# Optimization experiments

Hardware: AMD Instinct MI355X
Metric: run time of the kernel (lower is better)

## Reference

```python
"""Two-layer bidirectional hybrid encoder trunk with parallel head groups.

Each layer: adaLN-modulated pre-RMSNorm -> one combined q/k/v projection whose
columns are split between two head groups:
  * 8 heads of LongNet-style dilated sliding-window attention, patterns
    (window, dilation) = (128,1), (512,4), (2048,16), offsets split evenly on both
    sides, the three pattern outputs merged per position with softmax-denominator
    weights; QK-norm + partial rotary (first quarter of head dims, theta 5e5).
  * 8 heads of 2-D neighbourhood attention over the (ROWS, 64) token grid with a
    clamped min(8,ROWS) x 16 window and a learned per-head 2-D relative bias; QK-norm.
Head outputs are concatenated and sent through one output projection, then a
gated residual. Then adaLN-modulated pre-RMSNorm -> squared-ReLU MLP -> gated residual.

Inputs: x (BATCH, SEQ, D_MODEL), c (BATCH, D_MODEL), per-layer parameters stacked
over a leading DEPTH axis. Output: (BATCH, SEQ, D_MODEL).
"""
import jax, jax.numpy as jnp
from jax import lax
import numpy as np

D_MODEL = 2048
BATCH = 4
SEQ = 8192
DEPTH = 2

HEAD_DIM = 128
N_HEADS = D_MODEL // HEAD_DIM
N_HEADS_DIL = N_HEADS // 2
N_HEADS_NA = N_HEADS - N_HEADS_DIL
ROT_DIM = HEAD_DIM // 4
ROPE_THETA = 500000.0
DIL_PATTERNS = ((128, 1), (512, 4), (2048, 16))
BAND_BLOCK = 64
GRID_W = 64
NA_ROWS_MAX = 8
NA_COLS = 16
NA_Q_COLS = 16
NA_K_COLS = 32
D_FF = 4 * D_MODEL
EPS = 1e-6
NEG_INF = -1e30
W_DIL = 3 * N_HEADS_DIL * HEAD_DIM
W_NA = 3 * N_HEADS_NA * HEAD_DIM


def rms_norm_f32(x, g):
    xf = x.astype(jnp.float32)
    y = xf * lax.rsqrt(jnp.mean(xf * xf, axis=-1, keepdims=True) + EPS)
    return y * g.astype(jnp.float32)


def partial_rope(x):
    S = x.shape[1]
    pos = jnp.arange(S, dtype=jnp.float32)
    inv_freq = ROPE_THETA ** (-jnp.arange(0, ROT_DIM, 2, dtype=jnp.float32) / ROT_DIM)
    ang = pos[:, None] * inv_freq[None, :]
    cos = jnp.cos(ang)[None, :, None, :]
    sin = jnp.sin(ang)[None, :, None, :]
    half = ROT_DIM // 2
    x1 = x[..., :half]
    x2 = x[..., half:ROT_DIM]
    return jnp.concatenate([x1 * cos - x2 * sin, x2 * cos + x1 * sin, x[..., ROT_DIM:]], axis=-1)


def dilated_window_attn(q, k, v, window, dilation):
    B, S, H, hd = q.shape
    half = window // (2 * dilation)
    L = S // dilation
    nb = -(-L // BAND_BLOCK)
    Lp = nb * BAND_BLOCK
    pad = Lp - L

    def to_res(t):
        return t.reshape(B, L, dilation, H, hd).transpose(0, 2, 3, 1, 4)

    qr = jnp.pad(to_res(q), ((0, 0), (0, 0), (0, 0), (0, pad), (0, 0)))
    qb = qr.reshape(B, dilation, H, nb, BAND_BLOCK, hd)

    def band(t):
        tp = jnp.pad(to_res(t), ((0, 0), (0, 0), (0, 0), (BAND_BLOCK, BAND_BLOCK + pad), (0, 0)))
        tp = tp.reshape(B, dilation, H, nb + 2, BAND_BLOCK, hd)
        return jnp.concatenate([tp[:, :, :, :-2], tp[:, :, :, 1:-1], tp[:, :, :, 2:]], axis=4)

    kn = band(k)
    vn = band(v)
    n_i = np.arange(nb)[:, None, None]
    q_i = np.arange(BAND_BLOCK)[None, :, None]
    k_i = np.arange(3 * BAND_BLOCK)[None, None, :]
    rel = k_i - BAND_BLOCK - q_i
    key_abs = (n_i - 1) * BAND_BLOCK + k_i
    valid = (np.abs(rel) <= half) & (key_abs >= 0) & (key_abs < L)

    s = jnp.einsum('bzhnqd,bzhnkd->bzhnqk', qb, kn)
    s = jnp.where(valid, s, NEG_INF)
    m = jnp.max(s, axis=-1)
    p = jnp.exp(s - m[..., None])
    l = jnp.sum(p, axis=-1)
    o = jnp.einsum('bzhnqk,bzhnkd->bzhnqd', p, vn) / l[..., None]

    o = o.reshape(B, dilation, H, Lp, hd)[:, :, :, :L].transpose(0, 3, 1, 2, 4).reshape(B, S, H, hd)
    m = m.reshape(B, dilation, H, Lp)[..., :L].transpose(0, 3, 1, 2).reshape(B, S, H)
    l = l.reshape(B, dilation, H, Lp)[..., :L].transpose(0, 3, 1, 2).reshape(B, S, H)
    return o, m, l


def dilated_mixer(q, k, v):
    outs = [dilated_window_attn(q, k, v, w, d) for (w, d) in DIL_PATTERNS]
    m_all = jnp.stack([o[1] for o in outs], axis=0)
    m_max = jnp.max(m_all, axis=0)
    wts = jnp.stack([o[2] for o in outs], axis=0) * jnp.exp(m_all - m_max[None])
    o_all = jnp.stack([o[0] for o in outs], axis=0)
    return jnp.sum(wts[..., None] * o_all, axis=0) / jnp.sum(wts, axis=0)[..., None]


def neighborhood_attn(q, k, v, rpb):
    B, S, H, hd = q.shape
    rows = S // GRID_W
    kr = min(NA_ROWS_MAX, rows)
    ncb = GRID_W // NA_Q_COLS

    kstart = np.clip(np.arange(ncb) * NA_Q_COLS - NA_COLS // 2, 0, GRID_W - NA_K_COLS)
    colidx = kstart[:, None] + np.arange(NA_K_COLS)[None, :]
    qcol = (np.arange(ncb)[:, None] * NA_Q_COLS + np.arange(NA_Q_COLS)[None, :])[:, :, None]
    keycol = colidx[:, None, :]
    cs = np.clip(qcol - NA_COLS // 2, 0, GRID_W - NA_COLS)
    colmask = (keycol >= cs) & (keycol < cs + NA_COLS)
    coff = np.clip(keycol - qcol + NA_COLS - 1, 0, 2 * NA_COLS - 2)
    rpb_c = rpb.astype(jnp.float32)[:, :, coff]

    kg = k.reshape(B, rows, GRID_W, H, hd).transpose(0, 3, 1, 2, 4)
    vg = v.reshape(B, rows, GRID_W, H, hd).transpose(0, 3, 1, 2, 4)
    qg = q.reshape(B, rows, GRID_W, H, hd).transpose(1, 0, 3, 2, 4)

    def row_step(args):
        i, q_row = args
        rs = jnp.clip(i - kr // 2, 0, rows - kr)
        k_blk = lax.dynamic_slice_in_dim(kg, rs, kr, axis=2)[:, :, :, colidx]
        v_blk = lax.dynamic_slice_in_dim(vg, rs, kr, axis=2)[:, :, :, colidx]
        qb = q_row.reshape(B, H, ncb, NA_Q_COLS, hd)
        s = jnp.einsum('bhcqd,bhrckd->bhcqrk', qb, k_blk)
        roff = rs + jnp.arange(kr) - i + NA_ROWS_MAX - 1
        bias = rpb_c[:, roff].transpose(0, 2, 3, 1, 4)
        s = jnp.where(colmask[:, :, None, :], s + bias[None], NEG_INF)
        p = jax.nn.softmax(s.reshape(B, H, ncb, NA_Q_COLS, kr * NA_K_COLS), axis=-1)
        p = p.reshape(B, H, ncb, NA_Q_COLS, kr, NA_K_COLS)
        o = jnp.einsum('bhcqrk,bhrckd->bhcqd', p, v_blk)
        return o.reshape(B, H, GRID_W, hd)

    out = lax.map(row_step, (jnp.arange(rows), qg))
    return out.transpose(1, 0, 3, 2, 4).reshape(B, S, H, hd)


def setup_inputs(seed: int = 0) -> dict:
    key = jax.random.key(seed)
    ks = jax.random.split(key, 16)
    f32 = jnp.float32
    d = D_MODEL
    nrel_r = 2 * NA_ROWS_MAX - 1
    nrel_c = 2 * NA_COLS - 1
    return {
        'x': jax.random.normal(ks[0], (BATCH, SEQ, d), f32),
        'c': jax.random.normal(ks[1], (BATCH, d), f32),
        'ln1': 1.0 + 0.05 * jax.random.normal(ks[2], (DEPTH, d), f32),
        'w_ada': 0.5 * d ** -0.5 * jax.random.normal(ks[3], (DEPTH, d, 6 * d), f32),
        'b_ada': 0.01 * jax.random.normal(ks[4], (DEPTH, 6 * d), f32),
        'w_in': d ** -0.5 * jax.random.normal(ks[5], (DEPTH, d, W_DIL + W_NA), f32),
        'q_norm_dil': 1.0 + 0.05 * jax.random.normal(ks[6], (DEPTH, HEAD_DIM), f32),
        'k_norm_dil': 1.0 + 0.05 * jax.random.normal(ks[7], (DEPTH, HEAD_DIM), f32),
        'q_norm_na': 1.0 + 0.05 * jax.random.normal(ks[8], (DEPTH, HEAD_DIM), f32),
        'k_norm_na': 1.0 + 0.05 * jax.random.normal(ks[9], (DEPTH, HEAD_DIM), f32),
        'na_rel_bias': 0.1 * jax.random.normal(ks[10], (DEPTH, N_HEADS_NA, nrel_r, nrel_c), f32),
        'w_out': d ** -0.5 * jax.random.normal(ks[11], (DEPTH, d, d), f32),
        'ln2': 1.0 + 0.05 * jax.random.normal(ks[12], (DEPTH, d), f32),
        'w_mlp_in': d ** -0.5 * jax.random.normal(ks[13], (DEPTH, d, D_FF), f32),
        'w_mlp_out': D_FF ** -0.5 * jax.random.normal(ks[14], (DEPTH, D_FF, d), f32),
    }


def reference(x, c, ln1, w_ada, b_ada, w_in, q_norm_dil, k_norm_dil, q_norm_na, k_norm_na,
              na_rel_bias, w_out, ln2, w_mlp_in, w_mlp_out):
    B, S, D = x.shape
    scale = HEAD_DIM ** -0.5
    c_act = jax.nn.silu(c)
    for layer in range(DEPTH):
        mod = (c_act @ w_ada[layer] + b_ada[layer]).astype(jnp.float32)
        sh1, sc1, g1, sh2, sc2, g2 = jnp.split(mod[:, None, :], 6, axis=-1)

        h = (rms_norm_f32(x, ln1[layer]) * (1.0 + sc1) + sh1).astype(x.dtype)
        proj = h @ w_in[layer]
        p_dil = proj[..., :W_DIL].astype(jnp.float32).reshape(B, S, 3, N_HEADS_DIL, HEAD_DIM)
        p_na = proj[..., W_DIL:].astype(jnp.float32).reshape(B, S, 3, N_HEADS_NA, HEAD_DIM)

        qa = partial_rope(rms_norm_f32(p_dil[:, :, 0], q_norm_dil[layer])) * scale
        ka = partial_rope(rms_norm_f32(p_dil[:, :, 1], k_norm_dil[layer]))
        out_a = dilated_mixer(qa, ka, p_dil[:, :, 2])

        qb = rms_norm_f32(p_na[:, :, 0], q_norm_na[layer]) * scale
        kb = rms_norm_f32(p_na[:, :, 1], k_norm_na[layer])
        out_b = neighborhood_attn(qb, kb, p_na[:, :, 2], na_rel_bias[layer])

        mixed = jnp.concatenate([out_a, out_b], axis=2).reshape(B, S, D).astype(x.dtype)
        x = (x + g1 * (mixed @ w_out[layer])).astype(x.dtype)

        h2 = (rms_norm_f32(x, ln2[layer]) * (1.0 + sc2) + sh2).astype(x.dtype)
        hid = jnp.square(jax.nn.relu(h2 @ w_mlp_in[layer]))
        x = (x + g2 * (hid @ w_mlp_out[layer])).astype(x.dtype)
    return x
```

## Files before the change

kernel.hip:

```cpp
#include <hip/hip_runtime.h>
#include <hip/hip_cooperative_groups.h>
#include <cstdio>
#include <cstdint>
namespace cg = cooperative_groups;

#ifndef MK_MULTI
#define MK_MULTI 0
#endif

#define LAS __attribute__((address_space(3)))
typedef unsigned short bf16_t;
typedef short bf16x8 __attribute__((ext_vector_type(8)));
typedef short s16x4 __attribute__((ext_vector_type(4)));
typedef float f32x2 __attribute__((ext_vector_type(2)));
typedef float f32x4 __attribute__((ext_vector_type(4)));
typedef float f32x16 __attribute__((ext_vector_type(16)));
typedef unsigned u32x2 __attribute__((ext_vector_type(2)));
typedef unsigned u32x4 __attribute__((ext_vector_type(4)));
typedef __bf16 bf16x2_t __attribute__((ext_vector_type(2)));

constexpr int MTOK = 32768, DM = 2048, SEQ = 8192, NQKV = 6144, DFF = 8192;
constexpr int LDS_BYTES = 151552 + 16;
constexpr float QSCALE = 0.08838834764831845f * 1.4426950408889634f;
constexpr float EPSN = 1e-6f;
// ... 2 lines not shown
constexpr size_t OFF_WT_OUT = OFF_WT_IN + (size_t)NQKV * DM * 2;
constexpr size_t OFF_WT_MI = OFF_WT_OUT + (size_t)DM * DM * 2;
constexpr size_t OFF_WT_MO = OFF_WT_MI + (size_t)DFF * DM * 2;
constexpr size_t OFF_MOD = OFF_WT_MO + (size_t)DM * DFF * 2;
constexpr size_t OFF_ROPE = OFF_MOD + (size_t)2 * 4 * 12288 * 4;
constexpr size_t OFF_H = OFF_ROPE + (size_t)SEQ * 32 * 4;
constexpr size_t OFF_BIG = OFF_H + (size_t)MTOK * DM * 2;
constexpr size_t OFF_PART = OFF_BIG + (size_t)MTOK * DFF * 2;
constexpr size_t OFF_ML = OFF_PART + (size_t)3 * MTOK * 1024 * 2;
constexpr size_t OFF_BAR = OFF_ML + (size_t)3 * MTOK * 8 * 8;
constexpr size_t WS_END = OFF_BAR + 16384;

struct Params {
    const float *x, *c, *ln1, *w_ada, *b_ada, *w_in, *qnd, *knd, *qnn, *knn, *rpb, *w_out, *ln2, *w_mi, *w_mo;
    float* out;
    unsigned char* ws;
};

__device__ __forceinline__ unsigned pk2(float lo, float hi) { f32x2 v = {lo, hi}; return __builtin_bit_cast(unsigned, __builtin_convertvector(v, bf16x2_t)); }
__device__ __forceinline__ float bf_lo(unsigned w) { return __uint_as_float(w << 16); }
__device__ __forceinline__ float bf_hi(unsigned w) { return __uint_as_float(w & 0xffff0000u); }
__device__ __forceinline__ int clampi(int v, int lo, int hi) { return v < lo ? lo : (v > hi ? hi : v); }

namespace pg8 {
constexpr int BM = 256, BK = 64, HALF = 128, HTB = HALF * BK * 2, STAGE_BYTES = 8 * HTB, NXCD = 8, WGM = 8;
__host__ __device__ __forceinline__ int lds_byte(int r, int c) { const int st = (r >> 4) * 2 + (c >> 5), rr = r & 15, cc = c & 31, ob = rr * 64 + cc * 2; return st * 1024 + (ob ^ (((ob >> 9) & 1) << 5)); }
__host__ __device__ __forceinline__ void stage_rc(int b, int& R, int& C) { const int st = b / 1024, sb = b % 1024, swz = sb ^ (((sb >> 9) & 1) << 5); R = (st >> 1) * 16 + swz / 64; C = (st & 1) * 32 + (swz % 64) / 2; }
__host__ __device__ __forceinline__ int perm32(int rho) { const int n = rho >> 4, i = rho & 15; return 8 * (i >> 2) + 4 * n + (i & 3); }

struct Unit { int pm, pn; };
struct Gemm { const bf16_t* A; const bf16_t* Bt; int M, N, K; };

struct StaticOrder {
    int nM, nN, nwg, G, c;
    __device__ void init(int M, int N, int G_, int c_) { nM = M / BM; nN = N / BM; nwg = nM * nN; G = G_; c = c_; }
    __device__ bool next(int i, Unit& u) const {
        const long L = (long)i * G + c; if (L >= nwg) return false;
        int wgid = (int)L; { const int q = nwg / NXCD, r = nwg % NXCD, xcd = wgid % NXCD, off = wgid / NXCD; wgid = (xcd < r ? xcd * (q + 1) : r * (q + 1) + (xcd - r) * q) + off; }
        const int nig = WGM * nN, gid = wgid / nig, fm = gid * WGM, gsz = (nM - fm) < WGM ? (nM - fm) : WGM;
        u.pm = fm + ((wgid % nig) % gsz); u.pn = (wgid % nig) / gsz; return true;
    }
};


template <bool RB, bool OB>
struct EpiResid {
    static constexpr bool PERM = true;
    void* out; const void* resid; const float* gate;
    __device__ __forceinline__ void operator()(const f32x4 (&acc)[2][2][4][2], const Unit& u, int wr, int wc, int fr, int fq) const {
        asm volatile("" : "+v"(fr), "+v"(fq));
        const int row0 = u.pm * BM + wr * 64 + fr, col0 = u.pn * BM + wc * 32 + 8 * fq;
        const float* gp = gate + (size_t)(u.pm >> 5) * 12288 + col0;
        f32x4 gv[2][2];
#pragma unroll
        for (int bj = 0; bj < 2; ++bj)
#pragma unroll
            for (int n = 0; n < 2; ++n) gv[bj][n] = *(const f32x4*)(gp + bj * HALF + 4 * n);
#pragma unroll
        for (int ai = 0; ai < 2; ++ai)
#pragma unroll
            for (int m = 0; m < 4; ++m) {
                const size_t ro = (size_t)(row0 + ai * HALF + m * 16) * DM + col0;
#pragma unroll
                for (int bj = 0; bj < 2; ++bj) {
                    f32x4 r0, r1;
                    if (RB) { const u32x4 rw = *(const u32x4*)((const bf16_t*)resid + ro + bj * HALF);
                        r0 = (f32x4){bf_lo(rw.x), bf_hi(rw.x), bf_lo(rw.y), bf_hi(rw.y)}; r1 = (f32x4){bf_lo(rw.z), bf_hi(rw.z), bf_lo(rw.w), bf_hi(rw.w)}; }
                    else { r0 = *(const f32x4*)((const float*)resid + ro + bj * HALF); r1 = *(const f32x4*)((const float*)resid + ro + bj * HALF + 4); }
                    const f32x4 v0 = r0 + gv[bj][0] * acc[ai][bj][m][0], v1 = r1 + gv[bj][1] * acc[ai][bj][m][1];
                    if (OB) { u32x4 w; w.x = pk2(v0[0], v0[1]); w.y = pk2(v0[2], v0[3]); w.z = pk2(v1[0], v1[1]); w.w = pk2(v1[2], v1[3]); *(u32x4*)((bf16_t*)out + ro + bj * HALF) = w; }
                    else { *(f32x4*)((float*)out + ro + bj * HALF) = v0; *(f32x4*)((float*)out + ro + bj * HALF + 4) = v1; }
                }
// ... 247 lines not shown

__device__ __forceinline__ void phase_mod(const Params& p, LAS unsigned char* lds, const int tid, const int bid) {
    LAS float* cact = (LAS float*)lds;
    LAS float* red = (LAS float*)(lds + 32768);
    float* mod = (float*)(p.ws + OFF_MOD);
    for (int i = tid; i < 4 * DM; i += 512) { const float v = p.c[i]; cact[i] = v / (1.0f + __expf(-v)); }
    __syncthreads();
    const int c4 = tid % 24, ks = tid / 24;
    for (int job = bid; job < 256; job += gridDim.x) {
        const int l = job >> 7, n0 = (job & 127) * 96;
        const float* W = p.w_ada + (size_t)l * DM * 12288 + n0 + c4 * 4;
        f32x4 a0 = {0.f, 0.f, 0.f, 0.f}, a1 = a0, a2 = a0, a3 = a0;
        if (ks < 21) {
            for (int k = ks; k < DM; k += 21) {
                const f32x4 w = *(const f32x4*)(W + (size_t)k * 12288);
                a0 += w * cact[k]; a1 += w * cact[DM + k]; a2 += w * cact[2 * DM + k]; a3 += w * cact[3 * DM + k];
            }
            LAS float* rp = red + ks * 384 + c4 * 4;
            *(LAS f32x4*)(rp) = a0; *(LAS f32x4*)(rp + 96) = a1; *(LAS f32x4*)(rp + 192) = a2; *(LAS f32x4*)(rp + 288) = a3;
        }
        __syncthreads();
        if (tid < 384) {
            const int b = tid / 96, n = tid % 96; float s = 0.f;
            for (int q = 0; q < 21; ++q) s += red[q * 384 + tid];
            mod[(size_t)(l * 4 + b) * 12288 + n0 + n] = s + p.b_ada[l * 12288 + n0 + n];
        }
        __syncthreads();
    }
}

template <bool XB>
__device__ __forceinline__ void phase_norm(const void* xin, bf16_t* H, const float* ln, const float* modl, int sh_off, int sc_off, const int tid, const int bid) {
    const int lane = tid & 63, wave = tid >> 6;
    const int gw = bid * 8 + wave, NGW = gridDim.x * 8;
    const int rpw = 16;
    for (int chunk = gw; chunk < MTOK / rpw; chunk += NGW) {
        const int row0 = chunk * rpw, b = row0 >> 13;
        f32x4 A[8], Bv[8];
#pragma unroll
        for (int q = 0; q < 8; ++q) {
            const int col = 8 * lane + 512 * (q >> 1) + 4 * (q & 1);
            const f32x4 lv = *(const f32x4*)(ln + col);
            const f32x4 sc = *(const f32x4*)(modl + (size_t)b * 12288 + sc_off + col);
            Bv[q] = *(const f32x4*)(modl + (size_t)b * 12288 + sh_off + col);
            A[q] = lv * (sc + 1.0f);
        }
        for (int r = 0; r < rpw; ++r) {
            f32x4 v[8]; float ss = 0.f;
            if (XB) {
                const bf16_t* xr = (const bf16_t*)xin + (size_t)(row0 + r) * DM + 8 * lane;
#pragma unroll
                for (int j = 0; j < 4; ++j) { const u32x4 w = *(const u32x4*)(xr + 512 * j);
                    v[2 * j] = (f32x4){bf_lo(w.x), bf_hi(w.x), bf_lo(w.y), bf_hi(w.y)}; v[2 * j + 1] = (f32x4){bf_lo(w.z), bf_hi(w.z), bf_lo(w.w), bf_hi(w.w)}; }
            } else {
                const float* xr = (const float*)xin + (size_t)(row0 + r) * DM + 8 * lane;
#pragma unroll
                for (int j = 0; j < 4; ++j) { v[2 * j] = *(const f32x4*)(xr + 512 * j); v[2 * j + 1] = *(const f32x4*)(xr + 512 * j + 4); }
            }
#pragma unroll
            for (int q = 0; q < 8; ++q) ss += (v[q][0] * v[q][0] + v[q][1] * v[q][1]) + (v[q][2] * v[q][2] + v[q][3] * v[q][3]);
            const float rstd = rsqrtf(wave_sum(ss) * (1.0f / DM) + EPSN);
            bf16_t* orow = H + (size_t)(row0 + r) * DM + 8 * lane;
#pragma unroll
            for (int j = 0; j < 4; ++j) { const f32x4 y0 = v[2 * j] * rstd * A[2 * j] + Bv[2 * j], y1 = v[2 * j + 1] * rstd * A[2 * j + 1] + Bv[2 * j + 1];
                u32x4 w; w.x = pk2(y0[0], y0[1]); w.y = pk2(y0[2], y0[3]); w.z = pk2(y1[0], y1[1]); w.w = pk2(y1[2], y1[3]); *(u32x4*)(orow + 512 * j) = w; }
        }
    }
// ... 17 lines not shown
        kstride = 1; kbase = clampi(4 * rq - 4, 0, 120) * 64 + clampi(16 * cb - 8, 0, 32); valid = true;
    }
    if (!valid) return;
    const int hs0 = (NA ? 24 : 0) + head;
    const bf16_t* gp = QKV + ((size_t)(hs0 + (sub ? 16 : 8)) * MTOK + b * SEQ + 8 * (lane >> 4) * kstride + kbase) * 128 + (((lane & 15) ^ (sub ? 0 : ((lane >> 4) & 1))) * 8);
    const size_t kstep = (size_t)kstride * 128;
#pragma unroll
    for (int t = 0; t < 8; ++t) { __builtin_amdgcn_global_load_lds((const unsigned*)gp, (LAS unsigned*)(dst + t * VBLK), 16, 0, 0); gp += kstep; asm volatile("" : "+v"(gp)); }
}

template <int NA, int MG>
__device__ __forceinline__ void attn_pair_unit(const Params& p, int l, int u, LAS unsigned char* pl, int sub, int lane, int& g, const bool own0, const int nu) {
    constexpr int NS = NA ? 11 : 6;
    const bf16_t* QKV = (const bf16_t*)(p.ws + OFF_BIG);
    const int r = lane & 31, h = lane >> 5;
    int b, head, qrow;
    int dsh = 0, z = 0, l0 = 0, L = 0, pidx = 0, lq = 0;
    int R0 = 0, Rlast = 0, kstart = 0, iq = 0, cq = 0, rsq = 0, csq = 0, ua = 0, ub = 0;
    if (!NA) {
        const int qb = u & 127, rest = u >> 7; pidx = rest % 3; const int bh = rest / 3; b = bh >> 3; head = bh & 7;
        dsh = 2 * pidx; L = SEQ >> dsh; const int nq = 128 >> dsh; z = qb >> (7 - dsh); l0 = (qb & (nq - 1)) << 6; lq = l0 + 32 * sub;
        qrow = b * SEQ + (((lq + r) << dsh) + z);
    } else {
        const int cb = u & 3, rq = (u >> 2) & 31; const int bh = u >> 7; b = bh >> 3; head = bh & 7;
        const int i0 = 4 * rq, iA = i0 + 2 * sub;
        R0 = clampi(i0 - 4, 0, 120); Rlast = clampi(i0 - 1, 0, 120) + 7;
        ua = clampi(iA - 4, 0, 120); ub = clampi(iA - 3, 0, 120) + 7;
        kstart = clampi(16 * cb - 8, 0, 32);
        iq = iA + (r >> 4); cq = 16 * cb + (r & 15); rsq = clampi(iq - 4, 0, 120); csq = clampi(cq - 8, 0, 48);
        qrow = b * SEQ + iq * 64 + cq;
    }
    const int hs0 = (NA ? 24 : 0) + head;
    const int kstride = NA ? 1 : (1 << dsh);
    const bf16_t* dp = QKV + ((size_t)(hs0 + (sub ? 16 : 8)) * MTOK + b * SEQ + 8 * (lane >> 4) * kstride) * 128 + (((lane & 15) ^ (sub ? 0 : ((lane >> 4) & 1))) * 8);
    LAS unsigned char* dl = pl + (sub ? 2 * VTILE : 0);
    const size_t kstep = (size_t)kstride * 128;
#define ATT_KBASE(c) (NA ? ((R0 + (c)) * 64 + kstart) : (((l0 - 64 + 32 * (c)) << dsh) + z))
#define ATT_CVALID(c) (NA ? (R0 + (c) <= Rlast) : ((l0 - 64 + 32 * (c)) >= 0 && (l0 - 64 + 32 * (c)) < L))
#define ATT_DMA(c, slot) do { const bf16_t* gp_ = dp + (size_t)ATT_KBASE(c) * 128; LAS unsigned char* lb_ = dl + (slot) * VTILE; \
        _Pragma("unroll") for (int t = 0; t < 8; ++t) { __builtin_amdgcn_global_load_lds((const unsigned*)gp_, (LAS unsigned*)(lb_ + t * VBLK), 16, 0, 0); gp_ += kstep; asm volatile("" : "+v"(gp_)); } } while (0)
    LAS float* bl = (LAS float*)(pl + 4 * VTILE);
    if (NA) { const float* rb = p.rpb + ((size_t)l * 8 + head) * 465; for (int i = lane; i < 465; i += 64) bl[i] = rb[i] * 1.4426950408889634f; LDS_WAIT(); }
    if (own0 && ATT_CVALID(0)) ATT_DMA(0, g & 1);
    bf16x8 qf[8];
    { const bf16_t* qp = QKV + ((size_t)hs0 * MTOK + qrow) * 128 + 8 * h;
#pragma unroll
      for (int kk = 0; kk < 8; ++kk) qf[kk] = *(const bf16x8*)(qp + 16 * kk); }
    f32x16 o[4];
#pragma unroll
    for (int db = 0; db < 4; ++db)
#pragma unroll
        for (int i = 0; i < 16; ++i) o[db][i] = 0.f;
    float m_run = -1e30f, l_run = 0.f;
    const int i16 = lane & 15, tq = i16 >> 2, tp = i16 & 3, blk = (lane >> 4) & 1;
    const unsigned plw = (unsigned)(size_t)pl;
    const unsigned koff = (unsigned)((r & 7) * VBLK + (r >> 3) * 256 + 16 * (h ^ ((r >> 3) & 1)));
    const unsigned voff = (unsigned)(2 * VTILE + (4 * h + tq) * VBLK + 32 * blk + 8 * tp);
#define ATT_PV(vaddr_, pb0_, pb1_) do { \
        { s16x4 t0, t1, t2, t3, t4, t5, t6, t7; \
          asm volatile("ds_read_b64_tr_b16 %0, %8 offset:0\n\tds_read_b64_tr_b16 %1, %8 offset:256\n\tds_read_b64_tr_b16 %2, %8 offset:64\n\tds_read_b64_tr_b16 %3, %8 offset:320\n\t" \
                       "ds_read_b64_tr_b16 %4, %8 offset:128\n\tds_read_b64_tr_b16 %5, %8 offset:384\n\tds_read_b64_tr_b16 %6, %8 offset:192\n\tds_read_b64_tr_b16 %7, %8 offset:448\n\t" \
                       "s_waitcnt lgkmcnt(0)" \
                       : "=&v"(t0), "=&v"(t1), "=&v"(t2), "=&v"(t3), "=&v"(t4), "=&v"(t5), "=&v"(t6), "=&v"(t7) : "v"(vaddr_) : "memory"); \
          o[0] = MFMA32(__builtin_shufflevector(t0, t1, 0, 1, 2, 3, 4, 5, 6, 7), pb0_, o[0]); o[1] = MFMA32(__builtin_shufflevector(t2, t3, 0, 1, 2, 3, 4, 5, 6, 7), pb0_, o[1]); \
          o[2] = MFMA32(__builtin_shufflevector(t4, t5, 0, 1, 2, 3, 4, 5, 6, 7), pb0_, o[2]); o[3] = MFMA32(__builtin_shufflevector(t6, t7, 0, 1, 2, 3, 4, 5, 6, 7), pb0_, o[3]); } \
        { s16x4 t0, t1, t2, t3, t4, t5, t6, t7; \
          asm volatile("ds_read_b64_tr_b16 %0, %8 offset:512\n\tds_read_b64_tr_b16 %1, %8 offset:768\n\tds_read_b64_tr_b16 %2, %8 offset:576\n\tds_read_b64_tr_b16 %3, %8 offset:832\n\t" \
                       "ds_read_b64_tr_b16 %4, %8 offset:640\n\tds_read_b64_tr_b16 %5, %8 offset:896\n\tds_read_b64_tr_b16 %6, %8 offset:704\n\tds_read_b64_tr_b16 %7, %8 offset:960\n\t" \
                       "s_waitcnt lgkmcnt(0)" \
                       : "=&v"(t0), "=&v"(t1), "=&v"(t2), "=&v"(t3), "=&v"(t4), "=&v"(t5), "=&v"(t6), "=&v"(t7) : "v"(vaddr_) : "memory"); \
          o[0] = MFMA32(__builtin_shufflevector(t0, t1, 0, 1, 2, 3, 4, 5, 6, 7), pb1_, o[0]); o[1] = MFMA32(__builtin_shufflevector(t2, t3, 0, 1, 2, 3, 4, 5, 6, 7), pb1_, o[1]); \
          o[2] = MFMA32(__builtin_shufflevector(t4, t5, 0, 1, 2, 3, 4, 5, 6, 7), pb1_, o[2]); o[3] = MFMA32(__builtin_shufflevector(t6, t7, 0, 1, 2, 3, 4, 5, 6, 7), pb1_, o[3]); } } while (0)
    u32x4 pendA = {0u, 0u, 0u, 0u}, pendB = {0u, 0u, 0u, 0u}; bool pend = false; unsigned pendaddr = 0u;
#pragma unroll 1
    for (int c = 0; c < NS; ++c, ++g) {
        asm volatile("s_waitcnt vmcnt(0)" ::: "memory");
        __builtin_amdgcn_s_barrier();
        asm volatile("" ::: "memory");
        if (pend) { ATT_PV(pendaddr, __builtin_bit_cast(bf16x8, pendA), __builtin_bit_cast(bf16x8, pendB)); pend = false; }
        if (c + 1 < NS) { if (ATT_CVALID(c + 1)) ATT_DMA(c + 1, (g + 1) & 1); }
        else if (nu >= 0) attn_prefetch0<NA>(p, nu, sub, lane, dl + ((g + 1) & 1) * VTILE);
        bool use;
        int cl = 0;
        if (!NA) { cl = c - sub; use = ATT_CVALID(c) && cl >= 0 && cl <= 4; }
        else { const int krow = R0 + c; use = (krow >= ua) && (krow <= ub); }
        if (!use) continue;
        const unsigned slot = (unsigned)(g & 1) * VTILE;
        bf16x8 kf[8];
        asm volatile("ds_read_b128 %0, %8 offset:0\n\tds_read_b128 %1, %8 offset:32\n\tds_read_b128 %2, %8 offset:64\n\tds_read_b128 %3, %8 offset:96\n\t"
                     "ds_read_b128 %4, %8 offset:128\n\tds_read_b128 %5, %8 offset:160\n\tds_read_b128 %6, %8 offset:192\n\tds_read_b128 %7, %8 offset:224\n\t"
                     "s_waitcnt lgkmcnt(0)"
                     : "=&v"(kf[0]), "=&v"(kf[1]), "=&v"(kf[2]), "=&v"(kf[3]), "=&v"(kf[4]), "=&v"(kf[5]), "=&v"(kf[6]), "=&v"(kf[7])
                     : "v"(plw + slot + koff) : "memory");
        f32x16 s;
#pragma unroll
        for (int i = 0; i < 16; ++i) s[i] = 0.f;
#pragma unroll
        for (int kk = 0; kk < 8; ++kk) s = MFMA32(kf[kk], qf[kk], s);
        float cm = -1e30f;
#pragma unroll
        for (int i = 0; i < 16; ++i) {
            const int kr = (i & 3) + 8 * (i >> 2) + 4 * h;
            bool valid; float sv = s[i];
            if (!NA) { const int dj = 32 * cl + kr - r; valid = (dj >= 0) && (dj <= 128); if (cl >= 1 && cl <= 3) valid = true; }
            else { const int krow = R0 + c, kcol = kstart + kr;
                valid = (krow >= rsq) && (krow < rsq + 8) && (kcol >= csq) && (kcol < csq + 16);
                const int ro = clampi(krow - iq + 7, 0, 14), co = clampi(kcol - cq + 15, 0, 30); sv += bl[ro * 31 + co]; }
            sv = valid ? sv : -1e30f; s[i] = sv; cm = fmaxf(cm, sv);
        }
        cm = fmaxf(cm, __shfl_xor(cm, 32));
        const float m_new = fmaxf(m_run, cm), alpha = __builtin_amdgcn_exp2f(m_run - m_new);
        float ps = 0.f;
#pragma unroll
        for (int i = 0; i < 16; ++i) { float pv = __builtin_amdgcn_exp2f(s[i] - m_new); if (NA) pv = (s[i] > -1e29f) ? pv : 0.f; s[i] = pv; ps += pv; }
        l_run = l_run * alpha + ps; m_run = m_new;
        if (__builtin_amdgcn_ballot_w64(alpha != 1.0f) != 0ull) {
#pragma unroll
            for (int db = 0; db < 4; ++db)
#pragma unroll
                for (int i = 0; i < 16; ++i) o[db][i] *= alpha;
        }
        u32x4 pw0, pw1;
        pw0.x = pk2(s[0], s[1]); pw0.y = pk2(s[2], s[3]); pw0.z = pk2(s[4], s[5]); pw0.w = pk2(s[6], s[7]);
        pw1.x = pk2(s[8], s[9]); pw1.y = pk2(s[10], s[11]); pw1.z = pk2(s[12], s[13]); pw1.w = pk2(s[14], s[15]);
        if (sub == 0) { ATT_PV(plw + slot + voff, __builtin_bit_cast(bf16x8, pw0), __builtin_bit_cast(bf16x8, pw1)); }
        else { pendA = pw0; pendB = pw1; pendaddr = plw + slot + voff; pend = true; }
    }
    if (pend) { ATT_PV(pendaddr, __builtin_bit_cast(bf16x8, pendA), __builtin_bit_cast(bf16x8, pendB)); pend = false; }
#undef ATT_PV
#undef ATT_DMA
#undef ATT_KBASE
#undef ATT_CVALID
    LDS_WAIT();
    __builtin_amdgcn_s_barrier();
    asm volatile("" ::: "memory");
    const float lt = l_run + __shfl_xor(l_run, 32), inv = 1.0f / lt;
    const bool toH = NA || MG;
    bf16_t* dst = NA ? (bf16_t*)(p.ws + OFF_H) + 1024 + head * 128 : (MG ? (bf16_t*)(p.ws + OFF_H) + head * 128 : (bf16_t*)(p.ws + OFF_PART) + (size_t)pidx * MTOK * 1024 + head * 128);
    const int dpitch = toH ? DM : 1024;
    LAS unsigned char* sg = pl + (sub ? 0 : 2 * VTILE) + ((g - 1) & 1) * VTILE;
#pragma unroll
    for (int db = 0; db < 4; ++db)
#pragma unroll
        for (int gq = 0; gq < 4; ++gq) {
            u32x2 w; w.x = pk2(o[db][4 * gq] * inv, o[db][4 * gq + 1] * inv); w.y = pk2(o[db][4 * gq + 2] * inv, o[db][4 * gq + 3] * inv);
            *(LAS u32x2*)(sg + r * 256 + (((4 * db + gq) ^ (r & 15)) * 16) + 8 * h) = w;
        }
    if (MG && h == 0) { f32x2 ml3 = {m_run, lt}; *(LAS f32x2*)(sg + 8192 + r * 8) = ml3; }
    LDS_WAIT();
    { const int qr2 = lane >> 4;
#pragma unroll 4
      for (int t = 0; t < 8; ++t) {
          const int rr = 4 * t + qr2;
          int qrow2;
          if (!NA) qrow2 = b * SEQ + (((lq + rr) << dsh) + z); else qrow2 = b * SEQ + (iq - (r >> 4) + (rr >> 4)) * 64 + (cq - (r & 15)) + (rr & 15);
          u32x4 v = *(const LAS u32x4*)(sg + rr * 256 + (((lane & 15) ^ (rr & 15)) * 16));
          if (MG) {
              const f32x2 m3 = *(const LAS f32x2*)(sg + 8192 + rr * 8);
              const float* mlp = (const float*)(p.ws + OFF_ML);
              const f32x2 ma = *(const f32x2*)(mlp + (((size_t)qrow2) * 8 + head) * 2), mb = *(const f32x2*)(mlp + (((size_t)MTOK + qrow2) * 8 + head) * 2);
              const bf16_t* part = (const bf16_t*)(p.ws + OFF_PART);
              const u32x4 oa = *(const u32x4*)(part + (size_t)qrow2 * 1024 + head * 128 + (lane & 15) * 8);
              const u32x4 ob = *(const u32x4*)(part + ((size_t)MTOK + qrow2) * 1024 + head * 128 + (lane & 15) * 8);
              const float mm = fmaxf(ma[0], fmaxf(mb[0], m3[0]));
              const float wa = ma[1] * __builtin_amdgcn_exp2f(ma[0] - mm), wb = mb[1] * __builtin_amdgcn_exp2f(mb[0] - mm), w3 = m3[1] * __builtin_amdgcn_exp2f(m3[0] - mm);
              const float winv = 1.0f / (wa + wb + w3);
#pragma unroll
              for (int e = 0; e < 4; ++e) {
                  const float lo = (wa * bf_lo(oa[e]) + wb * bf_lo(ob[e]) + w3 * bf_lo(v[e])) * winv;
                  const float hi = (wa * bf_hi(oa[e]) + wb * bf_hi(ob[e]) + w3 * bf_hi(v[e])) * winv;
                  v[e] = pk2(lo, hi);
              }
          }
          *(u32x4*)(dst + (size_t)qrow2 * dpitch + (lane & 15) * 8) = v;
      }
    }
    LDS_WAIT();
    if (!NA && !MG && h == 0) { f32x2 ml = {m_run, lt}; *(f32x2*)((float*)(p.ws + OFF_ML) + (((size_t)pidx * MTOK + qrow) * 8 + head) * 2) = ml; }
}

__device__ __forceinline__ void phase_attn(const Params& p, int l, int stage, LAS unsigned char* lds, const int tid, const int bid) {
    const int lane = tid & 63, wave = __builtin_amdgcn_readfirstlane(tid >> 6), sub = wave >> 2, pairi = wave & 3;
    LAS unsigned char* pl = lds + pairi * PAIR_LDS;
    const int x = bid & 7, j = bid >> 3, ul = j * 4 + pairi;
    int g = 0;
#define ATT_UD(bh, pp) ((((bh) * 3 + (pp)) << 7) | ul)
#define ATT_UN(i) ((((i) * 8 + x) << 7) | ul)
    if (stage == 0) {
#pragma unroll 1
        for (int i = 0; i < 8; ++i) attn_pair_unit<0, 0>(p, l, ATT_UD((i >> 1) * 8 + x, i & 1), pl, sub, lane, g, i == 0, i < 7 ? ATT_UD(((i + 1) >> 1) * 8 + x, (i + 1) & 1) : -1);
    } else {
#pragma unroll 1
        for (int i = 0; i < 4; ++i) attn_pair_unit<0, 1>(p, l, ATT_UD(i * 8 + x, 2), pl, sub, lane, g, i == 0, i < 3 ? ATT_UD((i + 1) * 8 + x, 2) : -1);
#pragma unroll 1
        for (int i = 0; i < 4; ++i) attn_pair_unit<1, 0>(p, l, ATT_UN(i), pl, sub, lane, g, i == 0, i < 3 ? ATT_UN(i + 1) : -1);
    }
#undef ATT_UD
#undef ATT_UN
}

#define XB_TMO      128
#define XB_XCNT(j)  (256  + 64 * (j))
#define XB_XSUB(j)  (1280 + 64 * (j))
#define XB_XGEN(j)  (2304 + 64 * (j))
#define XB_TOP      3328
#define XB_TOPGEN   3392
#define XCD_BAR_WORDS 3456
#define XB_SPIN_CAP (1u << 22)
__device__ __forceinline__ unsigned xb_ld(unsigned* p)              { return __hip_atomic_load(p, __ATOMIC_RELAXED, __HIP_MEMORY_SCOPE_AGENT); }
__device__ __forceinline__ unsigned xb_add(unsigned* p, unsigned v) { return __hip_atomic_fetch_add(p, v, __ATOMIC_RELAXED, __HIP_MEMORY_SCOPE_AGENT); }
__device__ __forceinline__ unsigned xb_xcc_id() { return (unsigned)__builtin_amdgcn_s_getreg((3 << 11) | 20) & 0xFu; }
#define XB_SPIN(cond, bar) do { unsigned _sp = 0; while (cond) { __builtin_amdgcn_s_sleep(1); \
    if ((++_sp & 255u) == 0u) { if (xb_ld(&(bar)[XB_TMO])) break; if (_sp > XB_SPIN_CAP) { atomicAdd(&(bar)[XB_TMO], 1u); break; } } } } while (0)
__device__ __forceinline__ void xcd_barrier_post(unsigned* bar) {
    if (threadIdx.x == 0) (void)xb_add(&bar[XB_XCNT(xb_xcc_id())], 1u);
}
__device__ __forceinline__ void xcd_barrier_complete(unsigned* bar, unsigned x, unsigned& nloc, unsigned& nx) {
    const unsigned G = gridDim.x * gridDim.y * gridDim.z;
    unsigned sum, cnt, mine, sp = 0u;
    for (;;) {
        sum = 0u; cnt = 0u; mine = 0u;
#pragma unroll
        for (unsigned j = 0; j < 16; ++j) { const unsigned c = xb_ld(&bar[XB_XCNT(j)]); sum += c; cnt += (c > 0u) ? 1u : 0u; mine = (j == x) ? c : mine; }
        if (sum == G) break;
        __builtin_amdgcn_s_sleep(1);
        if ((++sp & 255u) == 0u) { if (xb_ld(&bar[XB_TMO])) break; if (sp > XB_SPIN_CAP) { atomicAdd(&bar[XB_TMO], 1u); break; } }
// ... 35 lines not shown
__device__ __forceinline__ void run_phase(int ph, LAS unsigned char* lds) {
    ParamsK pp = (ParamsK)__builtin_amdgcn_kernarg_segment_ptr();
    asm volatile("" : "+s"(pp));
    int tid = threadIdx.x, bid = blockIdx.x;
    asm volatile("" : "+v"(tid)); asm volatile("" : "+s"(bid));
    if (ph == 0) {
        Params p{}; p.ws = pp->ws; p.c = pp->c; p.w_ada = pp->w_ada; p.b_ada = pp->b_ada; p.w_in = pp->w_in; p.w_out = pp->w_out; p.w_mi = pp->w_mi; p.w_mo = pp->w_mo;
        rope_table(p, tid, bid);
        phase_mod(p, lds, tid, bid);
        convert_weights(p, 0, lds, tid, bid);
        return;
    }
    const int l = (ph - 1) >> 3, s = (ph - 1) & 7;
    pg8::StaticOrder S;
    switch (s) {
    case 0: {
        Params p{}; p.ws = pp->ws;
        if (l == 1) { p.w_in = pp->w_in; p.w_out = pp->w_out; p.w_mi = pp->w_mi; p.w_mo = pp->w_mo; convert_weights(p, 1, lds, tid, bid); }
        if (l == 0) phase_norm<false>(pp->x, (bf16_t*)(p.ws + OFF_H), pp->ln1, (const float*)(p.ws + OFF_MOD), 0, 2048, tid, bid);
        else phase_norm<true>(pp->out, (bf16_t*)(p.ws + OFF_H), pp->ln1 + DM, (const float*)(p.ws + OFF_MOD) + (size_t)4 * 12288, 0, 2048, tid, bid);
    } break;
    case 1: {
        unsigned char* ws = pp->ws;
        pg8::Gemm g{(const bf16_t*)(ws + OFF_H), (const bf16_t*)(ws + OFF_WT_IN), MTOK, NQKV, DM};
        S.init(MTOK, NQKV, gridDim.x, bid);
        pg8::EpiQKV E{(bf16_t*)(ws + OFF_BIG), pp->qnd + l * 128, pp->knd + l * 128, pp->qnn + l * 128, pp->knn + l * 128, (const float*)(ws + OFF_ROPE), (LAS float*)(lds + 131072)};
        pg8::gemm_phase(lds, g, S, E, tid);
    } break;
    case 2: { Params p{}; p.ws = pp->ws; p.rpb = pp->rpb; phase_attn(p, l, 0, lds, tid, bid); } break;
    case 3: { Params p{}; p.ws = pp->ws; p.rpb = pp->rpb; phase_attn(p, l, 1, lds, tid, bid); } break;
    case 4: {
        unsigned char* ws = pp->ws;
        pg8::Gemm g{(const bf16_t*)(ws + OFF_H), (const bf16_t*)(ws + OFF_WT_OUT), MTOK, DM, DM};
        S.init(MTOK, DM, gridDim.x, bid);
        const float* gate = (const float*)(ws + OFF_MOD) + (size_t)l * 4 * 12288 + 4096;
        if (l == 0) { pg8::EpiResid<false, true> E{ws + OFF_PART, pp->x, gate}; pg8::gemm_phase(lds, g, S, E, tid); }
        else { pg8::EpiResid<true, true> E{ws + OFF_PART, pp->out, gate}; pg8::gemm_phase(lds, g, S, E, tid); }
    } break;
    case 5: {
        unsigned char* ws = pp->ws;
        phase_norm<true>(ws + OFF_PART, (bf16_t*)(ws + OFF_H), pp->ln2 + l * DM, (const float*)(ws + OFF_MOD) + (size_t)l * 4 * 12288, 6144, 8192, tid, bid);
    } break;
    case 6: {
        unsigned char* ws = pp->ws;
        pg8::Gemm g{(const bf16_t*)(ws + OFF_H), (const bf16_t*)(ws + OFF_WT_MI), MTOK, DFF, DM};
        S.init(MTOK, DFF, gridDim.x, bid);
        pg8::EpiRelu2 E{(bf16_t*)(ws + OFF_BIG), DFF};
        pg8::gemm_phase(lds, g, S, E, tid);
    } break;
    case 7: {
        unsigned char* ws = pp->ws;
        pg8::Gemm g{(const bf16_t*)(ws + OFF_BIG), (const bf16_t*)(ws + OFF_WT_MO), MTOK, DM, DFF};
        S.init(MTOK, DM, gridDim.x, bid);
        const float* gate = (const float*)(ws + OFF_MOD) + (size_t)l * 4 * 12288 + 10240;
        if (l == 0) { pg8::EpiResid<true, true> E{pp->out, ws + OFF_PART, gate}; pg8::gemm_phase(lds, g, S, E, tid); }
        else { pg8::EpiResid<true, false> E{pp->out, ws + OFF_PART, gate}; pg8::gemm_phase(lds, g, S, E, tid); }
    } break;
    }
}

__global__ void __launch_bounds__(512, 2) hybrid_fwd(Params p, int ph_lo, int ph_hi) {
    extern __shared__ __attribute__((aligned(16))) unsigned char shm[];
    LAS unsigned char* lds = (LAS unsigned char*)shm;
    volatile LAS unsigned* st = (volatile LAS unsigned*)(lds + LDS_BYTES - 16);
    unsigned* bar = (unsigned*)(p.ws + OFF_BAR);
    const bool multi = (ph_hi - ph_lo) > 1;
    if (multi) {
        if (threadIdx.x == 0) { st[0] = 0u; st[1] = 0u; }
        xcd_barrier_post(bar);
    }
    if (ph_lo < 0) cg::this_grid().sync();
    for (int ph = ph_lo; ph < ph_hi; ++ph) {
        run_phase(ph, lds);
        if (ph + 1 < ph_hi) { unsigned* b2 = bar; asm volatile("" : "+s"(b2)); xcd_barrier(b2, st); }
    }
}

extern "C" void kernel_launch(void* const* d_in, const int* in_sizes, int n_in, void* d_out, int out_size, void* d_ws, size_t ws_size, hipStream_t stream) {
    static int ready = 0;
    if (!ready) {
        if (n_in != 15 || ws_size < WS_END) { fprintf(stderr, "kernel_launch: unexpected inputs (n_in %d, ws %zu, need %zu)\n", n_in, ws_size, (size_t)WS_END); ready = -1; return; }
        if (hipFuncSetAttribute((const void*)hybrid_fwd, hipFuncAttributeMaxDynamicSharedMemorySize, LDS_BYTES) != hipSuccess) { fprintf(stderr, "kernel_launch: hipFuncSetAttribute failed\n"); ready = -1; return; }
        ready = 1;
    }
    if (ready < 0) return;
    Params p{};
// ... 18 lines not shown
```

Measured before the change: 7.069 ms.

## Tune GEMM grouping, XCD-aware norm mapping, lazy softmax rescale, simplify attention PV

The out-projection and MLP-down GEMMs now use a workgroup group size of 4 instead of 8, and the norm phase remaps waves so each XCD handles contiguous rows. The attention loop drops the deferred PV pipelining for sub 1 and issues PV inline. Online-softmax rescaling now happens only when a new max exceeds the running max by more than 8 (lazy rescale), which skips multiplies but lets exponentials grow up to 2^8 before correction. DMA addressing switches to a base pointer plus a constant offset, and the relative-bias LDS load is hoisted out of each NA unit into a single load per head.

Result: no change. 6.947 ms, median of 2 (-1.7%).

```diff
diff --git a/kernel.hip b/kernel.hip
--- a/kernel.hip
+++ b/kernel.hip
@@ -58,12 +58,12 @@
 struct Gemm { const bf16_t* A; const bf16_t* Bt; int M, N, K; };
 
 struct StaticOrder {
-    int nM, nN, nwg, G, c;
-    __device__ void init(int M, int N, int G_, int c_) { nM = M / BM; nN = N / BM; nwg = nM * nN; G = G_; c = c_; }
+    int nM, nN, nwg, G, c, wgm;
+    __device__ void init(int M, int N, int G_, int c_, int wgm_ = WGM) { nM = M / BM; nN = N / BM; nwg = nM * nN; G = G_; c = c_; wgm = wgm_; }
     __device__ bool next(int i, Unit& u) const {
         const long L = (long)i * G + c; if (L >= nwg) return false;
         int wgid = (int)L; { const int q = nwg / NXCD, r = nwg % NXCD, xcd = wgid % NXCD, off = wgid / NXCD; wgid = (xcd < r ? xcd * (q + 1) : r * (q + 1) + (xcd - r) * q) + off; }
-        const int nig = WGM * nN, gid = wgid / nig, fm = gid * WGM, gsz = (nM - fm) < WGM ? (nM - fm) : WGM;
+        const int nig = wgm * nN, gid = wgid / nig, fm = gid * wgm, gsz = (nM - fm) < wgm ? (nM - fm) : wgm;
         u.pm = fm + ((wgid % nig) % gsz); u.pn = (wgid % nig) / gsz; return true;
     }
 };
@@ -377,7 +377,7 @@
 template <bool XB>
 __device__ __forceinline__ void phase_norm(const void* xin, bf16_t* H, const float* ln, const float* modl, int sh_off, int sc_off, const int tid, const int bid) {
     const int lane = tid & 63, wave = tid >> 6;
-    const int gw = bid * 8 + wave, NGW = gridDim.x * 8;
+    const int gw = (gridDim.x == 256) ? ((bid & 7) * 256 + (bid >> 3) * 8 + wave) : (bid * 8 + wave), NGW = gridDim.x * 8;
     const int rpw = 16;
     for (int chunk = gw; chunk < MTOK / rpw; chunk += NGW) {
         const int row0 = chunk * rpw, b = row0 >> 13;
@@ -461,15 +461,14 @@
     }
     const int hs0 = (NA ? 24 : 0) + head;
     const int kstride = NA ? 1 : (1 << dsh);
-    const bf16_t* dp = QKV + ((size_t)(hs0 + (sub ? 16 : 8)) * MTOK + b * SEQ + 8 * (lane >> 4) * kstride) * 128 + (((lane & 15) ^ (sub ? 0 : ((lane >> 4) & 1))) * 8);
+    const char* ubp = (const char*)(QKV + ((size_t)(hs0 + (sub ? 16 : 8)) * MTOK + b * SEQ) * 128);
+    const unsigned vo = (unsigned)((8 * (lane >> 4) * kstride) * 128 + (((lane & 15) ^ (sub ? 0 : ((lane >> 4) & 1))) * 8)) * 2u;
     LAS unsigned char* dl = pl + (sub ? 2 * VTILE : 0);
-    const size_t kstep = (size_t)kstride * 128;
 #define ATT_KBASE(c) (NA ? ((R0 + (c)) * 64 + kstart) : (((l0 - 64 + 32 * (c)) << dsh) + z))
 #define ATT_CVALID(c) (NA ? (R0 + (c) <= Rlast) : ((l0 - 64 + 32 * (c)) >= 0 && (l0 - 64 + 32 * (c)) < L))
-#define ATT_DMA(c, slot) do { const bf16_t* gp_ = dp + (size_t)ATT_KBASE(c) * 128; LAS unsigned char* lb_ = dl + (slot) * VTILE; \
-        _Pragma("unroll") for (int t = 0; t < 8; ++t) { __builtin_amdgcn_global_load_lds((const unsigned*)gp_, (LAS unsigned*)(lb_ + t * VBLK), 16, 0, 0); gp_ += kstep; asm volatile("" : "+v"(gp_)); } } while (0)
+#define ATT_DMA(c, slot) do { const char* gb_ = ubp + (size_t)ATT_KBASE(c) * 256; LAS unsigned char* lb_ = dl + (slot) * VTILE; \
+        _Pragma("unroll") for (int t = 0; t < 8; ++t) __builtin_amdgcn_global_load_lds((const unsigned*)(gb_ + (size_t)(t * kstride) * 256 + vo), (LAS unsigned*)(lb_ + t * VBLK), 16, 0, 0); } while (0)
     LAS float* bl = (LAS float*)(pl + 4 * VTILE);
-    if (NA) { const float* rb = p.rpb + ((size_t)l * 8 + head) * 465; for (int i = lane; i < 465; i += 64) bl[i] = rb[i] * 1.4426950408889634f; LDS_WAIT(); }
     if (own0 && ATT_CVALID(0)) ATT_DMA(0, g & 1);
     bf16x8 qf[8];
     { const bf16_t* qp = QKV + ((size_t)hs0 * MTOK + qrow) * 128 + 8 * h;
@@ -485,28 +484,10 @@
     const unsigned plw = (unsigned)(size_t)pl;
     const unsigned koff = (unsigned)((r & 7) * VBLK + (r >> 3) * 256 + 16 * (h ^ ((r >> 3) & 1)));
     const unsigned voff = (unsigned)(2 * VTILE + (4 * h + tq) * VBLK + 32 * blk + 8 * tp);
-#define ATT_PV(vaddr_, pb0_, pb1_) do { \
-        { s16x4 t0, t1, t2, t3, t4, t5, t6, t7; \
-          asm volatile("ds_read_b64_tr_b16 %0, %8 offset:0\n\tds_read_b64_tr_b16 %1, %8 offset:256\n\tds_read_b64_tr_b16 %2, %8 offset:64\n\tds_read_b64_tr_b16 %3, %8 offset:320\n\t" \
-                       "ds_read_b64_tr_b16 %4, %8 offset:128\n\tds_read_b64_tr_b16 %5, %8 offset:384\n\tds_read_b64_tr_b16 %6, %8 offset:192\n\tds_read_b64_tr_b16 %7, %8 offset:448\n\t" \
-                       "s_waitcnt lgkmcnt(0)" \
-                       : "=&v"(t0), "=&v"(t1), "=&v"(t2), "=&v"(t3), "=&v"(t4), "=&v"(t5), "=&v"(t6), "=&v"(t7) : "v"(vaddr_) : "memory"); \
-          o[0] = MFMA32(__builtin_shufflevector(t0, t1, 0, 1, 2, 3, 4, 5, 6, 7), pb0_, o[0]); o[1] = MFMA32(__builtin_shufflevector(t2, t3, 0, 1, 2, 3, 4, 5, 6, 7), pb0_, o[1]); \
-          o[2] = MFMA32(__builtin_shufflevector(t4, t5, 0, 1, 2, 3, 4, 5, 6, 7), pb0_, o[2]); o[3] = MFMA32(__builtin_shufflevector(t6, t7, 0, 1, 2, 3, 4, 5, 6, 7), pb0_, o[3]); } \
-        { s16x4 t0, t1, t2, t3, t4, t5, t6, t7; \
-          asm volatile("ds_read_b64_tr_b16 %0, %8 offset:512\n\tds_read_b64_tr_b16 %1, %8 offset:768\n\tds_read_b64_tr_b16 %2, %8 offset:576\n\tds_read_b64_tr_b16 %3, %8 offset:832\n\t" \
-                       "ds_read_b64_tr_b16 %4, %8 offset:640\n\tds_read_b64_tr_b16 %5, %8 offset:896\n\tds_read_b64_tr_b16 %6, %8 offset:704\n\tds_read_b64_tr_b16 %7, %8 offset:960\n\t" \
-                       "s_waitcnt lgkmcnt(0)" \
-                       : "=&v"(t0), "=&v"(t1), "=&v"(t2), "=&v"(t3), "=&v"(t4), "=&v"(t5), "=&v"(t6), "=&v"(t7) : "v"(vaddr_) : "memory"); \
-          o[0] = MFMA32(__builtin_shufflevector(t0, t1, 0, 1, 2, 3, 4, 5, 6, 7), pb1_, o[0]); o[1] = MFMA32(__builtin_shufflevector(t2, t3, 0, 1, 2, 3, 4, 5, 6, 7), pb1_, o[1]); \
-          o[2] = MFMA32(__builtin_shufflevector(t4, t5, 0, 1, 2, 3, 4, 5, 6, 7), pb1_, o[2]); o[3] = MFMA32(__builtin_shufflevector(t6, t7, 0, 1, 2, 3, 4, 5, 6, 7), pb1_, o[3]); } } while (0)
-    u32x4 pendA = {0u, 0u, 0u, 0u}, pendB = {0u, 0u, 0u, 0u}; bool pend = false; unsigned pendaddr = 0u;
-#pragma unroll 1
     for (int c = 0; c < NS; ++c, ++g) {
         asm volatile("s_waitcnt vmcnt(0)" ::: "memory");
         __builtin_amdgcn_s_barrier();
         asm volatile("" ::: "memory");
-        if (pend) { ATT_PV(pendaddr, __builtin_bit_cast(bf16x8, pendA), __builtin_bit_cast(bf16x8, pendB)); pend = false; }
         if (c + 1 < NS) { if (ATT_CVALID(c + 1)) ATT_DMA(c + 1, (g + 1) & 1); }
         else if (nu >= 0) attn_prefetch0<NA>(p, nu, sub, lane, dl + ((g + 1) & 1) * VTILE);
         bool use;
@@ -538,25 +519,36 @@
             sv = valid ? sv : -1e30f; s[i] = sv; cm = fmaxf(cm, sv);
         }
         cm = fmaxf(cm, __shfl_xor(cm, 32));
-        const float m_new = fmaxf(m_run, cm), alpha = __builtin_amdgcn_exp2f(m_run - m_new);
+        if (__builtin_amdgcn_ballot_w64(cm > m_run + 8.0f) != 0ull) {
+            const float m_new = fmaxf(m_run, cm), alpha = __builtin_amdgcn_exp2f(m_run - m_new);
+            l_run *= alpha; m_run = m_new;
+#pragma unroll
+            for (int db = 0; db < 4; ++db)
+#pragma unroll
+                for (int i = 0; i < 16; ++i) o[db][i] *= alpha;
+        }
         float ps = 0.f;
 #pragma unroll
-        for (int i = 0; i < 16; ++i) { float pv = __builtin_amdgcn_exp2f(s[i] - m_new); if (NA) pv = (s[i] > -1e29f) ? pv : 0.f; s[i] = pv; ps += pv; }
-        l_run = l_run * alpha + ps; m_run = m_new;
-        if (__builtin_amdgcn_ballot_w64(alpha != 1.0f) != 0ull) {
-#pragma unroll
-            for (int db = 0; db < 4; ++db)
-#pragma unroll
-                for (int i = 0; i < 16; ++i) o[db][i] *= alpha;
-        }
-        u32x4 pw0, pw1;
-        pw0.x = pk2(s[0], s[1]); pw0.y = pk2(s[2], s[3]); pw0.z = pk2(s[4], s[5]); pw0.w = pk2(s[6], s[7]);
-        pw1.x = pk2(s[8], s[9]); pw1.y = pk2(s[10], s[11]); pw1.z = pk2(s[12], s[13]); pw1.w = pk2(s[14], s[15]);
-        if (sub == 0) { ATT_PV(plw + slot + voff, __builtin_bit_cast(bf16x8, pw0), __builtin_bit_cast(bf16x8, pw1)); }
-        else { pendA = pw0; pendB = pw1; pendaddr = plw + slot + voff; pend = true; }
-    }
-    if (pend) { ATT_PV(pendaddr, __builtin_bit_cast(bf16x8, pendA), __builtin_bit_cast(bf16x8, pendB)); pend = false; }
-#undef ATT_PV
+        for (int i = 0; i < 16; ++i) { float pv = __builtin_amdgcn_exp2f(s[i] - m_run); if (NA) pv = (s[i] > -1e29f) ? pv : 0.f; s[i] = pv; ps += pv; }
+        l_run += ps;
+#pragma unroll
+        for (int s2 = 0; s2 < 2; ++s2) {
+            u32x4 pw; pw.x = pk2(s[8 * s2], s[8 * s2 + 1]); pw.y = pk2(s[8 * s2 + 2], s[8 * s2 + 3]); pw.z = pk2(s[8 * s2 + 4], s[8 * s2 + 5]); pw.w = pk2(s[8 * s2 + 6], s[8 * s2 + 7]);
+            const bf16x8 pb = __builtin_bit_cast(bf16x8, pw);
+            s16x4 t0, t1, t2, t3, t4, t5, t6, t7;
+            asm volatile("ds_read_b64_tr_b16 %0, %8 offset:%9\n\tds_read_b64_tr_b16 %1, %8 offset:%10\n\tds_read_b64_tr_b16 %2, %8 offset:%11\n\tds_read_b64_tr_b16 %3, %8 offset:%12\n\t"
+                         "ds_read_b64_tr_b16 %4, %8 offset:%13\n\tds_read_b64_tr_b16 %5, %8 offset:%14\n\tds_read_b64_tr_b16 %6, %8 offset:%15\n\tds_read_b64_tr_b16 %7, %8 offset:%16\n\t"
+                         "s_waitcnt lgkmcnt(0)"
+                         : "=&v"(t0), "=&v"(t1), "=&v"(t2), "=&v"(t3), "=&v"(t4), "=&v"(t5), "=&v"(t6), "=&v"(t7)
+                         : "v"(plw + slot + voff), "i"((2 * s2) * 256), "i"((2 * s2 + 1) * 256), "i"((2 * s2) * 256 + 64), "i"((2 * s2 + 1) * 256 + 64),
+                           "i"((2 * s2) * 256 + 128), "i"((2 * s2 + 1) * 256 + 128), "i"((2 * s2) * 256 + 192), "i"((2 * s2 + 1) * 256 + 192)
+                         : "memory");
+            o[0] = MFMA32(__builtin_shufflevector(t0, t1, 0, 1, 2, 3, 4, 5, 6, 7), pb, o[0]);
+            o[1] = MFMA32(__builtin_shufflevector(t2, t3, 0, 1, 2, 3, 4, 5, 6, 7), pb, o[1]);
+            o[2] = MFMA32(__builtin_shufflevector(t4, t5, 0, 1, 2, 3, 4, 5, 6, 7), pb, o[2]);
+            o[3] = MFMA32(__builtin_shufflevector(t6, t7, 0, 1, 2, 3, 4, 5, 6, 7), pb, o[3]);
+        }
+    }
 #undef ATT_DMA
 #undef ATT_KBASE
 #undef ATT_CVALID
@@ -621,6 +613,9 @@
     } else {
 #pragma unroll 1
         for (int i = 0; i < 4; ++i) attn_pair_unit<0, 1>(p, l, ATT_UD(i * 8 + x, 2), pl, sub, lane, g, i == 0, i < 3 ? ATT_UD((i + 1) * 8 + x, 2) : -1);
+        {
+          LAS float* bl = (LAS float*)(pl + 4 * VTILE); const float* rb = p.rpb + ((size_t)l * 8 + x) * 465;
+          for (int i = lane; i < 465; i += 64) bl[i] = rb[i] * 1.4426950408889634f; LDS_WAIT(); }
 #pragma unroll 1
         for (int i = 0; i < 4; ++i) attn_pair_unit<1, 0>(p, l, ATT_UN(i), pl, sub, lane, g, i == 0, i < 3 ? ATT_UN(i + 1) : -1);
     }
@@ -722,7 +717,7 @@
     case 4: {
         unsigned char* ws = pp->ws;
         pg8::Gemm g{(const bf16_t*)(ws + OFF_H), (const bf16_t*)(ws + OFF_WT_OUT), MTOK, DM, DM};
-        S.init(MTOK, DM, gridDim.x, bid);
+        S.init(MTOK, DM, gridDim.x, bid, 4);
         const float* gate = (const float*)(ws + OFF_MOD) + (size_t)l * 4 * 12288 + 4096;
         if (l == 0) { pg8::EpiResid<false, true> E{ws + OFF_PART, pp->x, gate}; pg8::gemm_phase(lds, g, S, E, tid); }
         else { pg8::EpiResid<true, true> E{ws + OFF_PART, pp->out, gate}; pg8::gemm_phase(lds, g, S, E, tid); }
@@ -741,7 +736,7 @@
     case 7: {
         unsigned char* ws = pp->ws;
         pg8::Gemm g{(const bf16_t*)(ws + OFF_BIG), (const bf16_t*)(ws + OFF_WT_MO), MTOK, DM, DFF};
-        S.init(MTOK, DM, gridDim.x, bid);
+        S.init(MTOK, DM, gridDim.x, bid, 4);
         const float* gate = (const float*)(ws + OFF_MOD) + (size_t)l * 4 * 12288 + 10240;
         if (l == 0) { pg8::EpiResid<true, true> E{pp->out, ws + OFF_PART, gate}; pg8::gemm_phase(lds, g, S, E, tid); }
         else { pg8::EpiResid<true, false> E{pp->out, ws + OFF_PART, gate}; pg8::gemm_phase(lds, g, S, E, tid); }
```
